# Kernel tuning notes

Measured on AMD Instinct MI355X. Metric: run time of the kernel, lower is better.

## Reference

```python
import jax, jax.numpy as jnp
from jax import lax

D_MODEL = 2048
BATCH = 4
SEQ = 2048
DEPTH = 2
DEC_BATCH = 128
DEC_SEQ = 4
PAST_LEN = 16384

HGRN_WIDTH = D_MODEL // 2
HGRN_HEAD_DIM = 128
HGRN_HEADS = HGRN_WIDTH // HGRN_HEAD_DIM
HGRN_CHUNK = 64
POOL_WIDTH = D_MODEL - HGRN_WIDTH
POOL_WINDOWS = (2, 4, 8, 16)
POOL_GROUPS = len(POOL_WINDOWS)
POOL_GROUP_DIM = POOL_WIDTH // POOL_GROUPS
POOL_BUF = max(POOL_WINDOWS) - 1
IN_PROJ_WIDTH = 4 * HGRN_WIDTH + POOL_WIDTH
PEER_HEADS = 8
PEER_N_KEYS = 128
PEER_N_EXPERTS = PEER_N_KEYS ** 2
PEER_TOPK = 16
PEER_QUERY_DIM = 256
PEER_HALF = PEER_QUERY_DIM // 2
PEER_BLOCK = 128
N_MOD = 6
EPS = 1e-6


def rmsnorm(x, g):
    xf = x.astype(jnp.float32)
    y = xf * lax.rsqrt(jnp.mean(xf * xf, axis=-1, keepdims=True) + EPS)
    return (y * g.astype(jnp.float32)).astype(x.dtype)


def modulate(x, shift, scale):
    return x * (1 + scale[:, None]) + shift[:, None]


def hgrn2_chunked(q, k, v, log_f, s0, chunk):
    dt = v.dtype
    B, T, H, DK = q.shape
    DV = v.shape[-1]
    n = -(-T // chunk)
    pad = n * chunk - T

    def prep(a):
        a = jnp.pad(a.astype(jnp.float32), ((0, 0), (0, pad), (0, 0), (0, 0)))
        return a.reshape(B, n, chunk, H, a.shape[-1]).swapaxes(0, 1)

    mask = jnp.tril(jnp.ones((chunk, chunk), dtype=bool))[None, :, :, None, None]

    def step(S, inp):
        qc, kc, vc, gc = inp
        G = jnp.cumsum(gc, axis=1)
        o_inter = jnp.einsum('bthk,bhkv->bthv', qc * jnp.exp(G), S)
        diff = G[:, :, None] - G[:, None, :]
        decay = jnp.exp(jnp.where(mask, diff, -jnp.inf))
        A = jnp.einsum('bthk,bshk,btshk->bths', qc, kc, decay)
        o_intra = jnp.einsum('bths,bshv->bthv', A, vc)
        g_end = G[:, -1]
        k_dec = kc * jnp.exp(g_end[:, None] - G)
        S_new = jnp.exp(g_end)[..., None] * S + jnp.einsum('bshk,bshv->bhkv', k_dec, vc)
        return S_new, o_inter + o_intra

    S_fin, o = lax.scan(step, s0.astype(jnp.float32), (prep(q), prep(k), prep(v), prep(log_f)))
    o = o.swapaxes(0, 1).reshape(B, n * chunk, H, DV)[:, :T]
    return o.astype(dt), S_fin.astype(s0.dtype)


def multiscale_pool(v, buf, start_pos):
    B, T, W = v.shape
    full = jnp.concatenate([buf.astype(v.dtype), v], axis=1)
    cs = jnp.pad(jnp.cumsum(full.astype(jnp.float32), axis=1), ((0, 0), (1, 0), (0, 0)))
    pos = start_pos + jnp.arange(T, dtype=jnp.int32)
    vf = v.astype(jnp.float32)
    outs = []
    for gi, w in enumerate(POOL_WINDOWS):
        sl = slice(gi * POOL_GROUP_DIM, (gi + 1) * POOL_GROUP_DIM)
        hi = cs[:, POOL_BUF + 1:POOL_BUF + 1 + T, sl]
        lo = cs[:, POOL_BUF + 1 - w:POOL_BUF + 1 - w + T, sl]
        cnt = jnp.minimum(w, pos + 1).astype(jnp.float32)
        outs.append((hi - lo) / cnt[None, :, None] - vf[..., sl])
    pooled = jnp.stack(outs, axis=2)
    return pooled, full[:, -POOL_BUF:]


def peer_ffn(h, wq, keys, u_tab, v_tab):
    B, T, D = h.shape
    N = B * T
    xt = h.reshape(N, D)
    qry = (xt @ wq).reshape(N, PEER_HEADS, 2, PEER_HALF).astype(jnp.float32)
    qry = qry * lax.rsqrt(jnp.mean(qry * qry, axis=-1, keepdims=True) + EPS)
    scores = jnp.einsum('nhpd,hpkd->nhpk', qry, keys.astype(jnp.float32))
    s1, i1 = lax.top_k(scores[:, :, 0], PEER_TOPK)
    s2, i2 = lax.top_k(scores[:, :, 1], PEER_TOPK)
    cand = (s1[..., :, None] + s2[..., None, :]).reshape(N, PEER_HEADS, PEER_TOPK * PEER_TOPK)
    cidx = (i1[..., :, None] * PEER_N_KEYS + i2[..., None, :]).reshape(N, PEER_HEADS, PEER_TOPK * PEER_TOPK)
    top_s, top_pos = lax.top_k(cand, PEER_TOPK)
    eidx = jnp.take_along_axis(cidx, top_pos, axis=-1)
    gate = jax.nn.softmax(top_s, axis=-1).astype(h.dtype)
    nb = -(-N // PEER_BLOCK)
    pad = nb * PEER_BLOCK - N
    xb = jnp.pad(xt, ((0, pad), (0, 0))).reshape(nb, PEER_BLOCK, D)
    eb = jnp.pad(eidx, ((0, pad), (0, 0), (0, 0))).reshape(nb, PEER_BLOCK, PEER_HEADS, PEER_TOPK)
    gb = jnp.pad(gate, ((0, pad), (0, 0), (0, 0))).reshape(nb, PEER_BLOCK, PEER_HEADS, PEER_TOPK)

    def block(args):
        xs, es, gs = args
        u = u_tab[es]
        a = jax.nn.gelu(jnp.einsum('bd,bhkd->bhk', xs, u), approximate=False) * gs
        return jnp.einsum('bhk,bhkd->bd', a, v_tab[es])

    out = lax.map(block, (xb, eb, gb)).reshape(nb * PEER_BLOCK, D)[:N]
    return out.reshape(B, T, D)


def hybrid_layer(x, c, hgrn_state, pool_buf, start_pos, lb, w_ada, b_ada, norm1_g, norm2_g,
                 w_in, w_out, hgrn_norm_g, pool_w, pool_b, pool_scale,
                 peer_wq, peer_keys, peer_u, peer_v):
    B, T, D = x.shape
    mod = jax.nn.silu(c) @ w_ada + b_ada
    sh1, sc1, g1, sh2, sc2, g2 = jnp.split(mod, N_MOD, axis=-1)
    h = modulate(rmsnorm(x, norm1_g), sh1, sc1)
    z = h @ w_in
    zq, zf, zi, zg, zp = jnp.split(
        z, [HGRN_WIDTH, 2 * HGRN_WIDTH, 3 * HGRN_WIDTH, 4 * HGRN_WIDTH], axis=-1)

    def heads(a):
        return a.reshape(B, T, HGRN_HEADS, HGRN_HEAD_DIM)

    q = jax.nn.silu(heads(zq))
    zf32 = heads(zf).astype(jnp.float32)
    lbh = lb.reshape(HGRN_HEADS, HGRN_HEAD_DIM).astype(jnp.float32)
    log_f = jnp.logaddexp(jnp.log(lbh), jnp.log1p(-lbh) + jax.nn.log_sigmoid(zf32))
    k = (1 - lbh) * jax.nn.sigmoid(-zf32)
    o, new_state = hgrn2_chunked(q, k, heads(zi), log_f, hgrn_state, min(HGRN_CHUNK, T))
    o_a = (rmsnorm(o, hgrn_norm_g) * jax.nn.silu(heads(zg))).reshape(B, T, HGRN_WIDTH)

    pooled, new_buf = multiscale_pool(zp, pool_buf, start_pos)
    pooled = pooled.astype(x.dtype)
    o_b = (jnp.einsum('btgi,gio->btgo', pooled, pool_w)
           + pool_b.reshape(POOL_GROUPS, POOL_GROUP_DIM)) * pool_scale.reshape(POOL_GROUPS, POOL_GROUP_DIM)
    o_b = o_b.reshape(B, T, POOL_WIDTH)

    mix = jnp.concatenate([o_a, o_b], axis=-1) @ w_out
    x = x + g1[:, None] * mix

    h2 = modulate(rmsnorm(x, norm2_g), sh2, sc2)
    x = x + g2[:, None] * peer_ffn(h2, peer_wq, peer_keys, peer_u, peer_v)
    return x, new_state, new_buf


def setup_inputs(seed: int = 0) -> dict:
    key = jax.random.key(seed)
    ks = jax.random.split(key, 24)

    def nrm(k, shape, scale):
        return jax.random.normal(k, shape, jnp.float32) * scale

    D = D_MODEL
    return {
        "x_prompt": nrm(ks[0], (BATCH, SEQ, D), 1.0),
        "x_sample": nrm(ks[1], (DEC_BATCH, DEC_SEQ, D), 1.0),
        "c_prompt": nrm(ks[2], (BATCH, D), 1.0),
        "c_sample": nrm(ks[3], (DEC_BATCH, D), 1.0),
        "state_hgrn": nrm(ks[4], (DEPTH, DEC_BATCH, HGRN_HEADS, HGRN_HEAD_DIM, HGRN_HEAD_DIM), 0.2),
        "state_pool": nrm(ks[5], (DEPTH, DEC_BATCH, POOL_BUF, POOL_WIDTH), 1.0),
        "w_ada": nrm(ks[6], (DEPTH, D, N_MOD * D), 0.5 * D ** -0.5),
        "b_ada": nrm(ks[7], (DEPTH, N_MOD * D), 0.01),
        "norm1_g": 1.0 + nrm(ks[8], (DEPTH, D), 0.02),
        "norm2_g": 1.0 + nrm(ks[9], (DEPTH, D), 0.02),
        "w_in": nrm(ks[10], (DEPTH, D, IN_PROJ_WIDTH), D ** -0.5),
        "w_out": nrm(ks[11], (DEPTH, D, D), D ** -0.5),
        "lb_logits": nrm(ks[12], (DEPTH, HGRN_WIDTH), 1.0),
        "hgrn_norm_g": 1.0 + nrm(ks[13], (DEPTH, HGRN_HEAD_DIM), 0.02),
        "pool_w": nrm(ks[14], (DEPTH, POOL_GROUPS, POOL_GROUP_DIM, POOL_GROUP_DIM), POOL_GROUP_DIM ** -0.5),
        "pool_b": nrm(ks[15], (DEPTH, POOL_WIDTH), 0.01),
        "pool_scale": 1.0 + nrm(ks[16], (DEPTH, POOL_WIDTH), 0.02),
        "peer_wq": nrm(ks[17], (DEPTH, D, PEER_HEADS * PEER_QUERY_DIM), D ** -0.5),
        "peer_keys": nrm(ks[18], (DEPTH, PEER_HEADS, 2, PEER_N_KEYS, PEER_HALF), PEER_HALF ** -0.5),
        "peer_u": nrm(ks[19], (DEPTH, PEER_N_EXPERTS, D), D ** -0.5),
        "peer_v": nrm(ks[20], (DEPTH, PEER_N_EXPERTS, D), PEER_HEADS ** -0.5),
        "final_g": 1.0 + nrm(ks[21], (D,), 0.02),
        "w_ada_final": nrm(ks[22], (D, 2 * D), 0.5 * D ** -0.5),
        "b_ada_final": nrm(ks[23], (2 * D,), 0.01),
    }


def reference(x_prompt, x_sample, c_prompt, c_sample, state_hgrn, state_pool,
              w_ada, b_ada, norm1_g, norm2_g, w_in, w_out, lb_logits, hgrn_norm_g,
              pool_w, pool_b, pool_scale, peer_wq, peer_keys, peer_u, peer_v,
              final_g, w_ada_final, b_ada_final):
    lb_all = jnp.cumsum(jax.nn.softmax(lb_logits.astype(jnp.float32), axis=0), axis=0)
    lb_all = lb_all - lb_all[0:1]

    zero_state = jnp.zeros((BATCH, HGRN_HEADS, HGRN_HEAD_DIM, HGRN_HEAD_DIM), x_prompt.dtype)
    zero_buf = jnp.zeros((BATCH, POOL_BUF, POOL_WIDTH), x_prompt.dtype)

    xp, xs = x_prompt, x_sample
    sp_list, bp_list, ss_list, bs_list = [], [], [], []
    for l in range(DEPTH):
        w = (lb_all[l], w_ada[l], b_ada[l], norm1_g[l], norm2_g[l], w_in[l], w_out[l],
             hgrn_norm_g[l], pool_w[l], pool_b[l], pool_scale[l],
             peer_wq[l], peer_keys[l], peer_u[l], peer_v[l])
        xp, sp, bp = hybrid_layer(xp, c_prompt, zero_state, zero_buf, 0, *w)
        xs, ss, bs = hybrid_layer(xs, c_sample, state_hgrn[l], state_pool[l], PAST_LEN, *w)
        sp_list.append(sp)
        bp_list.append(bp)
        ss_list.append(ss)
        bs_list.append(bs)

    def final_norm(x, c):
        mod = jax.nn.silu(c) @ w_ada_final + b_ada_final
        sh, sc = jnp.split(mod, 2, axis=-1)
        return modulate(rmsnorm(x, final_g), sh, sc)

    y_prompt = final_norm(xp, c_prompt)
    y_sample = final_norm(xs, c_sample)
    return (y_prompt, y_sample, jnp.stack(sp_list), jnp.stack(bp_list), jnp.stack(ss_list), jnp.stack(bs_list))
```

## Files before the change

### kernel.hip

```cpp
#ifndef HIPEMU
#include <hip/hip_runtime.h>
#include <cstdio>
#endif
#include <stdint.h>

#ifndef CFG_PB
#define CFG_PB 4
#define CFG_SEQ 2048
#define CFG_DB 128
#endif

#ifdef HIPEMU
#define DEV inline
#define LAS
#define READLANE_I(v, l) emu_readlane((v), (l))
#define READLANE_F(v, l) emu_readlane_f((v), (l))
#define MFMA_BF16(a, b, c) emu_mfma_bf16_16x16x32((a), (b), (c))
#define MFMA_F32(a, b, c) emu_mfma_f32_16x16x4((a), (b), (c))
#define __expf expf
#define __logf logf
#else
#define DEV __device__ __forceinline__
#define LAS __attribute__((address_space(3)))
#define READLANE_I(v, l) __builtin_amdgcn_readlane((v), (l))
// ... 575 lines not shown
        u32x2* oin = (u32x2*)(p.hg_oin + (size_t)unit * 64 * 128);
#pragma unroll
        for (int tt = 0; tt < 4; ++tt) {
            f32x4 acc = (f32x4){0.f, 0.f, 0.f, 0.f};
#pragma unroll
            for (int ks = 0; ks < 2; ++ks) {
                const bf16x8 a = *(const bf16x8*)(Ab + (16 * tt + c16) * VS + 32 * ks + 8 * g);
                const bf16x8 bb = *(const bf16x8*)(Vt + (16 * w + c16) * VS + 32 * ks + 8 * g);
                acc = MFMA_BF16(a, bb, acc);
            }
            oin[(tt * 8 + w) * 64 + lane] = (u32x2){pack2(acc[0], acc[1]), pack2(acc[2], acc[3])};
        }
        u32x2* ds = (u32x2*)(p.hg_ds + (size_t)unit * 128 * 128);
#pragma unroll
        for (int vt = 0; vt < 8; ++vt) {
            f32x4 acc = (f32x4){0.f, 0.f, 0.f, 0.f};
#pragma unroll
            for (int ks = 0; ks < 2; ++ks) {
                const bf16x8 a = *(const bf16x8*)(Kdt + (16 * w + c16) * VS + 32 * ks + 8 * g);
                const bf16x8 bb = *(const bf16x8*)(Vt + (16 * vt + c16) * VS + 32 * ks + 8 * g);
                acc = MFMA_BF16(a, bb, acc);
            }
            ds[(w * 8 + vt) * 64 + lane] = (u32x2){pack2(acc[0], acc[1]), pack2(acc[2], acc[3])};
        }
    }
    __syncthreads();
}

DEV void hgrn_scan_unit(const Params& p, int l, int su) {
    using namespace hg;
    const int tid = threadIdx.x, lane = tid & 63, w = tid >> 6, g = lane >> 4, c16 = lane & 15;
    const int vt = su % 8, bh = su / 8, b = bh / HH, h = bh % HH;
    f32x4 S = (f32x4){0.f, 0.f, 0.f, 0.f};
    for (int c = 0; c < NCHUNK; ++c) {
        const size_t unit = (size_t)bh * NCHUNK + c;
        u32x2 sw; sw.x = pack2(S[0], S[1]); sw.y = pack2(S[2], S[3]);
        *(u32x2*)(p.hg_sc + (unit * 128 + 16 * vt + c16) * 128 + 16 * w + 4 * g) = sw;
        const u32x2 dw = ((const u32x2*)(p.hg_ds + unit * 128 * 128))[(w * 8 + vt) * 64 + lane]; const f32x4 d = (f32x4){lo16(dw.x), hi16(dw.x), lo16(dw.y), hi16(dw.y)};
        const f32x4 gm = *(const f32x4*)(p.hg_gam + unit * HD + 16 * w + 4 * g);
        S = S * gm + d;
    }
    float* so = p.out + OFF_HP + ((size_t)(l * PB + b) * HH + h) * HD * HD;
#pragma unroll
    for (int r = 0; r < 4; ++r) so[(size_t)(16 * w + 4 * g + r) * HD + 16 * vt + c16] = S[r];
}

DEV void hgrn_post_unit(const Params& p, int l, int unit, unsigned char* lds) {
    using namespace hg;
    const int tid = threadIdx.x, lane = tid & 63, w = tid >> 6, g = lane >> 4, c16 = lane & 15;
    const int c = unit % NCHUNK, bh = unit / NCHUNK, b = bh / HH, h = bh % HH;
    float* Ob = (float*)lds;
    const size_t row0 = (size_t)b * SEQ + c * 64;
    const u32x2* oin = (const u32x2*)(p.hg_oin + (size_t)unit * 64 * 128);
    f32x4 acc[4];
#pragma unroll
    for (int tt = 0; tt < 4; ++tt) { const u32x2 ow = oin[(tt * 8 + w) * 64 + lane]; acc[tt] = (f32x4){lo16(ow.x), hi16(ow.x), lo16(ow.y), hi16(ow.y)}; }
    if (c > 0) {
        bf16x8 bfr[4];
#pragma unroll
        for (int ks = 0; ks < 4; ++ks) bfr[ks] = *(const bf16x8*)(p.hg_sc + ((size_t)unit * 128 + 16 * w + c16) * 128 + 32 * ks + 8 * g);
#pragma unroll
        for (int tt = 0; tt < 4; ++tt)
#pragma unroll
            for (int ks = 0; ks < 4; ++ks) { const bf16x8 a = *(const bf16x8*)(p.hg_qh + (row0 + 16 * tt + c16) * 1024 + h * HD + 32 * ks + 8 * g); acc[tt] = MFMA_BF16(a, bfr[ks], acc[tt]); }
    }
#pragma unroll
    for (int tt = 0; tt < 4; ++tt)
#pragma unroll
        for (int r = 0; r < 4; ++r) Ob[(16 * tt + 4 * g + r) * OS + 16 * w + c16] = acc[tt][r];
    __syncthreads();
    {
        const int t = tid >> 3, part = tid & 7; const size_t row = row0 + t;
        float ov[16]; float ss = 0.f;
#pragma unroll
        for (int q = 0; q < 4; ++q) { const f32x4 x = *(const f32x4*)(Ob + t * OS + 16 * part + 4 * q); ov[4 * q] = x[0]; ov[4 * q + 1] = x[1]; ov[4 * q + 2] = x[2]; ov[4 * q + 3] = x[3];
            ss += x[0] * x[0] + x[1] * x[1] + x[2] * x[2] + x[3] * x[3]; }
        ss += __shfl_xor(ss, 1); ss += __shfl_xor(ss, 2); ss += __shfl_xor(ss, 4);
        const float rstd = rsqrtf(ss * (1.0f / HD) + EPS);
        const bf16_t* zg = p.z + row * ZW + 3072 + h * HD + 16 * part;
        const u32x4 za = *(const u32x4*)zg, zc = *(const u32x4*)(zg + 8);
        const unsigned zw[8] = {za.x, za.y, za.z, za.w, zc.x, zc.y, zc.z, zc.w};
        const float* gn = p.hgrn_norm_g + l * HD + 16 * part;
        unsigned ow[8];
#pragma unroll
        for (int q = 0; q < 8; ++q) { const float a0 = ov[2 * q] * rstd * gn[2 * q] * siluf_(lo16(zw[q])), a1 = ov[2 * q + 1] * rstd * gn[2 * q + 1] * siluf_(hi16(zw[q])); ow[q] = pack2(a0, a1); }
        bf16_t* dst = p.cat + row * D + h * HD + 16 * part;
        *(u32x4*)dst = (u32x4){ow[0], ow[1], ow[2], ow[3]}; *(u32x4*)(dst + 8) = (u32x4){ow[4], ow[5], ow[6], ow[7]};
    }
    __syncthreads();
}

DEV void hgrn_sample_unit(const Params& p, int l, int unit, unsigned char* lds) {
    const int tid = threadIdx.x, lane = tid & 63, w = tid >> 6;
    const int b = unit / HH, h = unit % HH;
    float* fS = (float*)lds; float* kS = fS + 512; float* qS = kS + 512; float* vS = qS + 512; float* red = vS + 512; float* part = red + 4 * 4 * 128;
    const int r0 = NP + b * DSEQ;
    {
        const int t = tid >> 7, kk = tid & 127; const bf16_t* zr = p.z + (size_t)(r0 + t) * ZW + h * HD + kk;
        float lbv = 0.f; if (l > 0) lbv = sigmoidf_(p.lb_logits[HH * HD + h * HD + kk] - p.lb_logits[h * HD + kk]);
        const float zq = bf2f(zr[0]), zf = fminf(fmaxf(bf2f(zr[1024]), -80.f), 80.f), zi = bf2f(zr[2048]);
        const float e = __expf(-zf), sg = 1.0f / (1.0f + e);
        fS[tid] = lbv + (1.0f - lbv) * sg; kS[tid] = (1.0f - lbv) * (e * sg); qS[tid] = siluf_(zq); vS[tid] = zi;
    }
    const int v = tid & 127, kq = tid >> 7;
    const float* s0 = p.state_hgrn + ((size_t)(l * DB + b) * HH + h) * HD * HD + (size_t)(32 * kq) * HD + v;
    float S[32];
#pragma unroll
    for (int i = 0; i < 32; ++i) S[i] = s0[(size_t)i * HD];
    __syncthreads();
#pragma unroll
    for (int t = 0; t < 4; ++t) {
        const float vv = vS[t * 128 + v]; float po = 0.f;
#pragma unroll
// ... 76 lines not shown
#define MBCNT(mask) __builtin_popcountll((mask) & ((1ull << emu_lane()) - 1ull))
#define POPC64(m) __builtin_popcountll(m)
#else
#define MBCNT(mask) ((int)__builtin_amdgcn_mbcnt_hi((unsigned)((mask) >> 32), __builtin_amdgcn_mbcnt_lo((unsigned)(mask), 0u)))
#define POPC64(m) __popcll(m)
#endif
DEV unsigned fkey(float f) { const unsigned u = __float_as_uint(f); return u ^ ((unsigned)((int)u >> 31) | 0x80000000u); }
DEV unsigned long long lowest_n_bits(unsigned long long m, int n) { unsigned long long r = 0ull; while (n > 0 && m) { const unsigned long long b = m & (~m + 1ull); r |= b; m ^= b; --n; } return r; }
#ifdef HIPEMU
#define DPPU_XOR1(v) __shfl((v), emu_lane() ^ 1)
#define DPPU_XOR2(v) __shfl((v), emu_lane() ^ 2)
#define DPPU_HMIRROR(v) __shfl((v), (emu_lane() & ~7) | (7 - (emu_lane() & 7)))
#else
template <int CTRL> DEV unsigned dpp_u(unsigned v) { return (unsigned)__builtin_amdgcn_update_dpp(0, (int)v, CTRL, 0xf, 0xf, true); }
#define DPPU_XOR1(v) dpp_u<0xB1>(v)
#define DPPU_XOR2(v) dpp_u<0x4E>(v)
#define DPPU_HMIRROR(v) dpp_u<0x141>(v)
#endif
template <int GL> DEV unsigned group_sum(unsigned c) { c += DPPU_XOR1(c); c += DPPU_XOR2(c); if (GL == 8) c += DPPU_HMIRROR(c); return c; }
template <int GL> DEV unsigned group_or(unsigned c) { c |= DPPU_XOR1(c); c |= DPPU_XOR2(c); if (GL == 8) c |= DPPU_HMIRROR(c); return c; }
template <int GL> DEV float group_maxf(float v) { v = fmaxf(v, DPP_XOR1(v)); v = fmaxf(v, DPP_XOR2(v)); if (GL == 8) v = fmaxf(v, DPP_HMIRROR(v)); return v; }
template <int GL> DEV float group_sumf(float v) { v += DPP_XOR1(v); v += DPP_XOR2(v); if (GL == 8) v += DPP_HMIRROR(v); return v; }
DEV unsigned bytesum(unsigned w) { return (w * 0x01010101u) >> 24; }
template <int GL> DEV unsigned group_excl_prefix(unsigned c, int sub) {
    const unsigned sh = 8u * (unsigned)(sub & 3);
    unsigned wlo = (GL == 4 || sub < 4) ? (c << sh) : 0u, whi = (GL == 8 && sub >= 4) ? (c << sh) : 0u;
    wlo = group_or<GL>(wlo);
    unsigned r;
    if (GL == 4) r = bytesum(wlo & ((1u << sh) - 1u));
    else { whi = group_or<GL>(whi); r = sub < 4 ? bytesum(wlo & ((1u << sh) - 1u)) : bytesum(wlo) + bytesum(whi & ((1u << sh) - 1u)); }
    return r;
}
DEV float fkey_inv(unsigned k) { return __uint_as_float((k & 0x80000000u) ? (k ^ 0x80000000u) : ~k); }
template <int GL> DEV unsigned group_top16(const unsigned (&k)[32], bool active, int sub, unsigned& pos0) {
    unsigned mxk = 0u;
#pragma unroll
    for (int i = 0; i < 32; ++i) mxk = k[i] > mxk ? k[i] : mxk;
    { unsigned o = DPPU_XOR1(mxk); mxk = o > mxk ? o : mxk; o = DPPU_XOR2(mxk); mxk = o > mxk ? o : mxk; if (GL == 8) { o = DPPU_HMIRROR(mxk); mxk = o > mxk ? o : mxk; } }
    unsigned L0 = mxk > 0x01000000u ? mxk - 0x01000000u : 0u, c0 = 0u;
#pragma unroll
    for (int i = 0; i < 32; ++i) c0 += (k[i] > L0) ? 1u : 0u;
    c0 = group_sum<GL>(c0);
    unsigned L = c0 > 16u ? L0 + 1u : 0u, R = active ? mxk : 0u, cR = 0u;
    if (!active) L = 0u;
    if (c0 == 16u && active) { L = L0; R = L0; cR = 16u; }
    for (;;) {
        if (__ballot(L < R) == 0ull) break;
        const unsigned mid = L + ((R - L) >> 1);
        unsigned c = 0u;
#pragma unroll
        for (int i = 0; i < 32; ++i) c += (k[i] > mid) ? 1u : 0u;
        c = group_sum<GL>(c);
        const bool le = c <= 16u, hit = c == 16u;
        R = le ? mid : R; cR = le ? c : cR; L = hit ? mid : (le ? L : mid + 1u);
    }
    unsigned mask = 0u;
#pragma unroll
    for (int i = 0; i < 32; ++i) mask |= (k[i] > R) ? (1u << i) : 0u;
    const unsigned need = 16u - cR;
    if (__ballot(active && need > 0u) != 0ull) {
        unsigned eqm = 0u;
#pragma unroll
        for (int i = 0; i < 32; ++i) eqm |= (k[i] == R) ? (1u << i) : 0u;
        const unsigned eqc = (unsigned)__builtin_popcount(eqm), before = group_excl_prefix<GL>(eqc, sub);
        unsigned take = need > before ? need - before : 0u; if (take > eqc) take = eqc;
        if (!active) take = 0u;
        while (take > 0u) { const unsigned b = eqm & (~eqm + 1u); mask |= b; eqm ^= b; --take; }
    }
    if (!active) mask = 0u;
    pos0 = group_excl_prefix<GL>((unsigned)__builtin_popcount(mask), sub);
    return mask;
}
constexpr int SEL_NT = 4;
constexpr int SEL_RS = 144;
DEV void select_step(const Params& p, int l, int tt0, int tstride, int ntile, int h, unsigned char* lds, const bf16x8 (&kh)[2][4], const bf16x8 (&kl)[2][4]) {
    const int tid = threadIdx.x, lane = tid & 63, w = tid >> 6, g = lane >> 4, c16 = lane & 15;
    constexpr int NTK = SEL_NT * 16;
    constexpr int QRS = 264;
    bf16_t* qh = (bf16_t*)lds;
    bf16_t* ql = qh + NTK * QRS;
    float* sc = (float*)(ql + NTK * QRS);
    float* ts = sc + 2 * NTK * SEL_RS;
    int* ti = (int*)(ts + 2 * NTK * 16);
#pragma unroll
    for (int k = 0; k < SEL_NT; ++k) {
        const int tk = tid >> 5, part = tid & 31; const int tok = (tt0 + k * tstride) * 16 + tk;
        f32x4 a = (f32x4){0.f, 0.f, 0.f, 0.f}, b2 = a;
        if (k < ntile && tok < NTOK) { const float* q = p.qry + (size_t)tok * D + h * 256 + part * 8; a = *(const f32x4*)q; b2 = *(const f32x4*)(q + 4); }
        float ss = a[0] * a[0] + a[1] * a[1] + a[2] * a[2] + a[3] * a[3] + b2[0] * b2[0] + b2[1] * b2[1] + b2[2] * b2[2] + b2[3] * b2[3];
        ss += __shfl_xor(ss, 1); ss += __shfl_xor(ss, 2); ss += __shfl_xor(ss, 4); ss += __shfl_xor(ss, 8);
        const float rn = rsqrtf(ss * (1.0f / 128.0f) + EPS);
        const float v[8] = {a[0] * rn, a[1] * rn, a[2] * rn, a[3] * rn, b2[0] * rn, b2[1] * rn, b2[2] * rn, b2[3] * rn};
        unsigned hi[4], lo[4];
#pragma unroll
        for (int j = 0; j < 4; ++j) { hi[j] = pack2(v[2 * j], v[2 * j + 1]); lo[j] = pack2(v[2 * j] - lo16(hi[j]), v[2 * j + 1] - hi16(hi[j])); }
        *(u32x4*)(qh + (k * 16 + tk) * QRS + part * 8) = (u32x4){hi[0], hi[1], hi[2], hi[3]}; *(u32x4*)(ql + (k * 16 + tk) * QRS + part * 8) = (u32x4){lo[0], lo[1], lo[2], lo[3]};
    }
    __syncthreads();
    for (int k = 0; k < ntile; ++k) {
#pragma unroll
        for (int ph = 0; ph < 2; ++ph) {
            f32x4 acc = (f32x4){0.f, 0.f, 0.f, 0.f};
#pragma unroll
            for (int ks = 0; ks < 4; ++ks) {
                const bf16x8 ah = *(const bf16x8*)(qh + (k * 16 + c16) * QRS + ph * 128 + 32 * ks + 8 * g), al = *(const bf16x8*)(ql + (k * 16 + c16) * QRS + ph * 128 + 32 * ks + 8 * g);
                acc = MFMA_BF16(al, kh[ph][ks], acc); acc = MFMA_BF16(ah, kl[ph][ks], acc); acc = MFMA_BF16(ah, kh[ph][ks], acc);
            }
            const int kidx = 16 * w + c16;
#pragma unroll
            for (int r = 0; r < 4; ++r) sc[(ph * NTK + k * 16 + 4 * g + r) * SEL_RS + (kidx >> 5) * 36 + (kidx & 31)] = acc[r];
        }
    }
    __syncthreads();
    {
        const int row = tid >> 2, sub = tid & 3; const bool active = ((row % NTK) >> 4) < ntile;
        unsigned k[32];
#pragma unroll
        for (int i4 = 0; i4 < 8; ++i4) { const f32x4 v = *(const f32x4*)(sc + row * SEL_RS + sub * 36 + 4 * i4); k[4 * i4] = fkey(v[0]); k[4 * i4 + 1] = fkey(v[1]); k[4 * i4 + 2] = fkey(v[2]); k[4 * i4 + 3] = fkey(v[3]); }
        unsigned pos; const unsigned mask = group_top16<4>(k, active, sub, pos);
#pragma unroll
        for (int i = 0; i < 32; ++i) if ((mask >> i) & 1u) { if (pos < 16u) { ts[row * 16 + pos] = fkey_inv(k[i]); ti[row * 16 + pos] = 32 * sub + i; } ++pos; }
    }
    __syncthreads();
    {
        const int tk = tid >> 3, sub = tid & 7; const bool active = (tk >> 4) < ntile; const int tok = (tt0 + (tk >> 4) * tstride) * 16 + (tk & 15);
        const float s1a = ts[tk * 16 + 2 * sub], s1b = ts[tk * 16 + 2 * sub + 1];
        unsigned k[32];
#pragma unroll
        for (int j4 = 0; j4 < 4; ++j4) { const f32x4 s2 = *(const f32x4*)(ts + (NTK + tk) * 16 + 4 * j4);
#pragma unroll
            for (int j = 0; j < 4; ++j) { k[4 * j4 + j] = fkey(s1a + s2[j]); k[16 + 4 * j4 + j] = fkey(s1b + s2[j]); } }
        unsigned pos; const unsigned mask = group_top16<8>(k, active, sub, pos);
        const int i1a = ti[tk * 16 + 2 * sub], i1b = ti[tk * 16 + 2 * sub + 1];
        int i2v[16];
#pragma unroll
        for (int j4 = 0; j4 < 4; ++j4) { const u32x4 t4 = *(const u32x4*)(ti + (NTK + tk) * 16 + 4 * j4); i2v[4 * j4] = (int)t4.x; i2v[4 * j4 + 1] = (int)t4.y; i2v[4 * j4 + 2] = (int)t4.z; i2v[4 * j4 + 3] = (int)t4.w; }
        u32x2* lst = (u32x2*)sc;
#pragma unroll
        for (int i = 0; i < 32; ++i) if ((mask >> i) & 1u) { if (pos < 16u) lst[tk * 16 + pos] = (u32x2){__float_as_uint(fkey_inv(k[i])), (unsigned)((i < 16 ? i1a : i1b) * 128 + i2v[i & 15])}; ++pos; }
    }
    __syncthreads();
#pragma unroll
    for (int r = 0; r < NTK / 32; ++r) {
        const int tk = (tid >> 4) + 32 * r, slot = tid & 15; const int tok = (tt0 + (tk >> 4) * tstride) * 16 + (tk & 15);
        const u32x2 en = ((const u32x2*)sc)[tk * 16 + slot];
        const float v = __uint_as_float(en.x); const int e = (int)en.y;
        float mx = v; mx = fmaxf(mx, DPP_XOR1(mx)); mx = fmaxf(mx, DPP_XOR2(mx)); mx = fmaxf(mx, DPP_HMIRROR(mx)); mx = fmaxf(mx, DPP_RMIRROR(mx));
        const float ex = __expf(v - mx);
        float sm = ex; sm += DPP_XOR1(sm); sm += DPP_XOR2(sm); sm += DPP_HMIRROR(sm); sm += DPP_RMIRROR(sm);
        if ((tk >> 4) < ntile && tok < NTOK) { const size_t o = (size_t)tok * 128 + h * 16 + slot;
            p.eidx[o] = (unsigned short)e; p.gate[o] = ex / sm * p.sv[l * NE + e]; p.iscu[o] = p.su[l * NE + e]; }
    }
    __syncthreads();
}
DEV void phase_select(const Params& p, int l, unsigned char* lds) {
    const int ntt = (NTOK + 15) / 16, lane = threadIdx.x & 63, w = threadIdx.x >> 6, g = lane >> 4, c16 = lane & 15;
    const bool fixed = (gridDim.x % 8u) == 0u;
    const int nq = fixed ? (int)(gridDim.x >> 3) : 1;
    for (int hh = 0; hh < (fixed ? 1 : 8); ++hh) {
        const int h = fixed ? (int)(blockIdx.x & 7) : hh;
        bf16x8 kh[2][4], kl[2][4];
#pragma unroll
        for (int ph = 0; ph < 2; ++ph)
#pragma unroll
            for (int ks = 0; ks < 4; ++ks) { const float* kr = p.peer_keys + ((size_t)((l * 8 + h) * 2 + ph) * 128 + 16 * w + c16) * 128 + 32 * ks + 8 * g;
                const f32x4 a = *(const f32x4*)kr, b2 = *(const f32x4*)(kr + 4); const float v[8] = {a[0], a[1], a[2], a[3], b2[0], b2[1], b2[2], b2[3]};
                u32x4 hi, lo; unsigned hw[4], lw[4];
#pragma unroll
                for (int j = 0; j < 4; ++j) { hw[j] = pack2(v[2 * j], v[2 * j + 1]); lw[j] = pack2(v[2 * j] - lo16(hw[j]), v[2 * j + 1] - hi16(hw[j])); }
                hi = (u32x4){hw[0], hw[1], hw[2], hw[3]}; lo = (u32x4){lw[0], lw[1], lw[2], lw[3]};
                kh[ph][ks] = __builtin_bit_cast(bf16x8, hi); kl[ph][ks] = __builtin_bit_cast(bf16x8, lo); }
        const int first = fixed ? (int)(blockIdx.x >> 3) : (int)blockIdx.x, stride = fixed ? nq : (int)gridDim.x;
        for (int tt0 = first; tt0 < ntt; tt0 += SEL_NT * stride) {
            int ntile = 0;
#pragma unroll
            for (int k = 0; k < SEL_NT; ++k) if (tt0 + k * stride < ntt) ntile = k + 1;
            select_step(p, l, tt0, stride, ntile, h, lds, kh, kl);
        }
    }
}

constexpr int PEER_TB = 272;
struct PeerDeal { int xs_first, xs_step, t_begin, t_end; };
DEV PeerDeal peer_deal() {
// ... 17 lines not shown
    for (int t0 = dl.t_begin; t0 < dl.t_end; t0 += PEER_TB) {
        const int nb = dl.t_end - t0 < PEER_TB ? dl.t_end - t0 : PEER_TB;
        for (int ch = 0; ch < 2; ++ch) {
            const int c0 = 256 * xs + 128 * ch + 16 * j8;
            const unsigned char* Us = U + (size_t)(2 * xs + ch) * NE * 128 + 16 * j8;
            PeerTok nx; if (w < nb) peer_fetch_u(p, t0 + w, c0, g8, nx);
            for (int tk = w; tk < nb; tk += 8) {
                const int t = t0 + tk;
                const PeerTok cu = nx;
                const unsigned ew[8] = {cu.e0.x, cu.e0.y, cu.e0.z, cu.e0.w, cu.e1.x, cu.e1.y, cu.e1.z, cu.e1.w}; unsigned ev[16];
#pragma unroll
                for (int i = 0; i < 8; ++i) { ev[2 * i] = ew[i] & 0xffffu; ev[2 * i + 1] = ew[i] >> 16; }
                u32x4 q[16];
#pragma unroll
                for (int i = 0; i < 16; ++i) q[i] = *(const u32x4*)(Us + (size_t)ev[i] * 128);
                if (tk + 8 < nb) peer_fetch_u(p, t + 8, c0, g8, nx);
                const u32x4 ha = cu.ha, hb = cu.hb;
                const f32x2 hf[8] = {{lo16(ha.x), hi16(ha.x)}, {lo16(ha.y), hi16(ha.y)}, {lo16(ha.z), hi16(ha.z)}, {lo16(ha.w), hi16(ha.w)}, {lo16(hb.x), hi16(hb.x)}, {lo16(hb.y), hi16(hb.y)}, {lo16(hb.z), hi16(hb.z)}, {lo16(hb.w), hi16(hb.w)}};
                float ps[16];
#pragma unroll
                for (int i = 0; i < 16; ++i) { f32x2 dq[8]; fp8x16_dec2(q[i], dq); f32x2 a = dq[0] * hf[0];
#pragma unroll
                    for (int k = 1; k < 8; ++k) a = __builtin_elementwise_fma(dq[k], hf[k], a);
                    ps[i] = a[0] + a[1]; }
                float q8[8], q4[4], q2[2];
#pragma unroll
                for (int k = 0; k < 8; ++k) { const float keep = b2 ? ps[8 + k] : ps[k], send = b2 ? ps[k] : ps[8 + k]; q8[k] = keep + DPP_HMIRROR(send); }
#pragma unroll
                for (int k = 0; k < 4; ++k) { const float keep = b1 ? q8[4 + k] : q8[k], send = b1 ? q8[k] : q8[4 + k]; q4[k] = keep + DPP_XOR2(send); }
#pragma unroll
                for (int k = 0; k < 2; ++k) { const float keep = b0 ? q4[2 + k] : q4[k], send = b0 ? q4[k] : q4[2 + k]; q2[k] = keep + DPP_XOR1(send); }
                float* lrow = lp + tk * 128 + 16 * g8 + 2 * j8;
                if (ch == 0) { lrow[0] = q2[0]; lrow[1] = q2[1]; }
                else { const size_t o = (size_t)t * 128 + 16 * g8 + 2 * j8;
                    float* dst = p.part + ((size_t)t * 8 + xs) * 128 + 16 * g8 + 2 * j8;
                    dst[0] = (q2[0] + lrow[0]) * p.iscu[o]; dst[1] = (q2[1] + lrow[1]) * p.iscu[o + 1]; }
            }
        }
    }
}
DEV void phase_peer_c(const Params& p) {
    const size_t n = (size_t)NTOK * 128, gs = (size_t)gridDim.x * 512;
    for (size_t i = (size_t)blockIdx.x * 512 + threadIdx.x; i < n; i += gs) {
        const size_t t = i >> 7; const int pr = (int)(i & 127); float sacc = 0.f;
#pragma unroll
        for (int x = 0; x < 8; ++x) sacc += p.part[(t * 8 + x) * 128 + pr];
        p.ab16[i] = (bf16_t)f2bf(gelu_erf(sacc) * p.gate[i]);
    }
}
struct PeerTokV { u32x4 e0, e1, a0, a1; f32x2 x1, g2; };
DEV void peer_fetch_v(const Params& p, int l, int t, int col, int g8, PeerTokV& k) {
    const u32x4* ep = (const u32x4*)(p.eidx + (size_t)t * 128 + 16 * g8); k.e0 = ep[0]; k.e1 = ep[1];
    const u32x4* ap = (const u32x4*)(p.ab16 + (size_t)t * 128 + 16 * g8); k.a0 = ap[0]; k.a1 = ap[1];
    k.x1 = *(const f32x2*)(p.xa + (size_t)t * D + col); k.g2 = *(const f32x2*)(p.modbuf + (size_t)tok_batch(t) * MODW + l * NMOD + 5 * D + col);
}
DEV void phase_peer_v(const Params& p, int l, unsigned char* lds) {
    const int lane = threadIdx.x & 63, w = threadIdx.x >> 6, j8 = lane & 7, g8 = lane >> 3;
    const bool b3 = (g8 & 1) != 0, b4 = (g8 & 2) != 0, b5 = (g8 & 4) != 0;
    const PeerDeal dl = peer_deal();
    const unsigned char* V = p.v8 + (size_t)l * NE * D;
    for (int xs = dl.xs_first; xs < 8; xs += dl.xs_step)
        for (int ch = 0; ch < 2; ++ch) {
            const int c0 = 256 * xs + 128 * ch + 16 * j8, col = c0 + (b3 ? 8 : 0) + (b4 ? 4 : 0) + (b5 ? 2 : 0);
            const unsigned char* Vs = V + (size_t)(2 * xs + ch) * NE * 128 + 16 * j8;
            PeerTokV nx; if (dl.t_begin + w < dl.t_end) peer_fetch_v(p, l, dl.t_begin + w, col, g8, nx);
            for (int t = dl.t_begin + w; t < dl.t_end; t += 8) {
                const PeerTokV cu = nx;
                const unsigned ew[8] = {cu.e0.x, cu.e0.y, cu.e0.z, cu.e0.w, cu.e1.x, cu.e1.y, cu.e1.z, cu.e1.w}; unsigned ev[16];
#pragma unroll
                for (int i = 0; i < 8; ++i) { ev[2 * i] = ew[i] & 0xffffu; ev[2 * i + 1] = ew[i] >> 16; }
                u32x4 q[16];
#pragma unroll
                for (int i = 0; i < 16; ++i) q[i] = *(const u32x4*)(Vs + (size_t)ev[i] * 128);
                if (t + 8 < dl.t_end) peer_fetch_v(p, l, t + 8, col, g8, nx);
                const unsigned aw[8] = {cu.a0.x, cu.a0.y, cu.a0.z, cu.a0.w, cu.a1.x, cu.a1.y, cu.a1.z, cu.a1.w}; float av[16];
#pragma unroll
                for (int i = 0; i < 8; ++i) { av[2 * i] = lo16(aw[i]); av[2 * i + 1] = hi16(aw[i]); }
                f32x2 acc2[8];
#pragma unroll
                for (int k = 0; k < 8; ++k) acc2[k] = (f32x2){0.f, 0.f};
// ... 128 lines not shown
    }
    if (IN(1)) { LOADP(); phase_convert(p, lds, 1); GRID_BAR(); }
#define LAYER(l) do { \
        constexpr int base = 2 + 12 * (l); \
        if (IN(base + 0)) { for (int rep = 0; rep < DUP_N(base + 0); ++rep) { LOADP(); phase_norm(p, (l) == 0 ? p.x_prompt : p.xb, (l) == 0 ? p.x_sample : p.xb + (size_t)NP * D, p.norm1_g + (l) * D, (l) * NMOD + 0 * D, (l) * NMOD + 1 * D, p.hA, nullptr); GRID_BAR(); } } \
        if (IN(base + 1)) { for (int rep = 0; rep < DUP_N(base + 1); ++rep) { LOADP(); \
            pg8::Gemm g{p.hA, p.wt_in + (size_t)(l) * ZW * D, MPAD, ZW, D}; pg8::StaticOrder S; S.init(MPAD, ZW, gridDim.x, blockIdx.x); \
            pg8::EpiBf16 E{p.z, ZW}; \
            pg8::gemm_phase<pg8::EpiBf16, pg8::StaticOrder>(GLDS, g, S, E); } } \
        if (IN(base + 1)) { LOADP(); phase_tbl_slot(p, (l)); GRID_BAR(); } \
        if (IN(base + 2)) { for (int rep = 0; rep < DUP_N(base + 2); ++rep) { LOADP(); phase_mix1(p, (l), lds); GRID_BAR(); } } \
        if (IN(base + 3)) { for (int rep = 0; rep < DUP_N(base + 3); ++rep) { LOADP(); phase_mix2(p, (l)); GRID_BAR(); } } \
        if (IN(base + 4)) { LOADP(); phase_mix3(p, (l), lds); } \
        if (IN(base + 4)) { LOADP(); \
            pg8::Gemm g{p.pooled, p.wt_pool + (size_t)(l) * 1024 * 256, 4 * MPAD, 1024, 256}; pg8::PoolOrder S{(int)gridDim.x, (int)(gridDim.x - 1 - blockIdx.x)}; \
            pg8::EpiPool E{p.cat, p.pool_b + (l) * PW, p.pool_scale + (l) * PW}; \
            pg8::gemm_phase<pg8::EpiPool, pg8::PoolOrder>(GLDS, g, S, E); \
            GRID_BAR(); } \
        if (IN(base + 5)) { for (int rep = 0; rep < DUP_N(base + 5); ++rep) { LOADP(); \
            pg8::Gemm g{p.cat, p.wt_out + (size_t)(l) * D * D, MBIG, D, D}; pg8::StaticOrder S; S.init(MBIG, D, gridDim.x, blockIdx.x); \
            pg8::EpiResid E{(l) == 0 ? p.x_prompt : p.xb, (l) == 0 ? p.x_sample : p.xb + (size_t)NP * D, p.modbuf + (l) * NMOD + 2 * D, p.xa}; \
            pg8::gemm_phase<pg8::EpiResid, pg8::StaticOrder>(GLDS, g, S, E); \
            { SmallResid sf{E.xlo, E.xhi, E.gmod, E.out}; small_gemm(p.cat, p.wt_out + (size_t)(l) * D * D, D, lds, sf); } \
            GRID_BAR(); } } \
        if (IN(base + 6)) { for (int rep = 0; rep < DUP_N(base + 6); ++rep) { LOADP(); phase_norm(p, p.xa, p.xa + (size_t)NP * D, p.norm2_g + (l) * D, (l) * NMOD + 3 * D, (l) * NMOD + 4 * D, p.hB, nullptr); GRID_BAR(); } } \
        if (IN(base + 7)) { for (int rep = 0; rep < DUP_N(base + 7); ++rep) { LOADP(); \
            pg8::Gemm g{p.hB, p.wt_q + (size_t)(l) * D * D, MBIG, D, D}; pg8::StaticOrder S; S.init(MBIG, D, gridDim.x, blockIdx.x); \
            pg8::EpiF32 E{p.qry, D}; \
            pg8::gemm_phase<pg8::EpiF32, pg8::StaticOrder>(GLDS, g, S, E); \
            { SmallF32 sf{p.qry}; small_gemm(p.hB, p.wt_q + (size_t)(l) * D * D, D, lds, sf); } \
            GRID_BAR(); } } \
        if (IN(base + 8)) { for (int rep = 0; rep < DUP_N(base + 8); ++rep) { LOADP(); phase_select(p, (l), lds); GRID_BAR(); } } \
        if (IN(base + 9)) { for (int rep = 0; rep < DUP_N(base + 9); ++rep) { LOADP(); phase_peer_u(p, (l), lds); GRID_BAR(); } } \
        if (IN(base + 10)) { LOADP(); phase_peer_c(p); GRID_BAR(); } \
        if (IN(base + 11)) { for (int rep = 0; rep < DUP_N(base + 11); ++rep) { LOADP(); phase_peer_v(p, (l), lds); GRID_BAR(); } } \
    } while (0)
    LAYER(0);
    LAYER(1);
    if (IN(26)) { LOADP(); phase_norm(p, p.xb, p.xb + (size_t)NP * D, p.final_g, 2 * NMOD, 2 * NMOD + D, nullptr, p.out + OFF_Y); }
#undef LAYER
#undef IN
#undef GRID_BAR
#undef GLDS
#undef LOADP
}

struct WsLayout { size_t bar, modbuf, csil, wt_ada, wt_in, wt_out, wt_q, wt_pool, u8, v8, su, sv, iscu, part, hg_oin, hg_ds, hg_gam, hg_qh, hg_sc, hA, hB, z, pooled, cat, xa, xb, qry, eidx, gate, ab16, end; };
static WsLayout ws_layout() {
    WsLayout L; size_t o = 0;
    auto take = [&](size_t bytes) { const size_t r = o; o += (bytes + 255) & ~(size_t)255; return r; };
    L.bar = take(16384);
    L.modbuf = take((size_t)256 * MODW * 4);
    L.csil = take((size_t)256 * D * 2);
    L.wt_ada = take((size_t)MODW * D * 2);
    L.wt_in = take((size_t)2 * ZW * D * 2);
    L.wt_out = take((size_t)2 * D * D * 2);
    L.wt_q = take((size_t)2 * D * D * 2);
    L.wt_pool = take((size_t)2 * 1024 * 256 * 2);
    L.u8 = take((size_t)2 * NE * D);
    L.v8 = take((size_t)2 * NE * D);
    L.su = take((size_t)2 * NE * 4);
    L.sv = take((size_t)2 * NE * 4);
    L.iscu = take((size_t)MPAD * 128 * 4);
    L.part = take((size_t)MPAD * 8 * 128 * 4);
    L.hg_oin = take((size_t)hg::NUNIT * 64 * 128 * 2);
    L.hg_ds = take((size_t)hg::NUNIT * 128 * 128 * 2);
    L.hg_gam = take((size_t)hg::NUNIT * 128 * 4);
// ... 57 lines not shown
```

Before: 2.464 ms.

## Prune product-key candidates, batch HGRN scan loads, defer expert scale application

The HGRN chunk scan now loads 16 chunks of decay and delta data before running the serial recurrence, and the post unit issues all of its global loads before the MFMAs. The PEER select step sorts each sub-key top-16 list with a DPP row-rank, then scores only the 56 candidate pairs (i,j) with (i+1)(j+1)<=16 instead of all 256 pairs. The per-expert u/v scales move from select and peer_u into the peer_c combine pass, which removes the iscu buffer traffic. The changes are meant to hide load latency, cut top-k work and reduce memory traffic, at the cost of more registers, extra LDS syncs and a candidate table that thread 0 builds in every step.

```diff
diff --git a/kernel.hip b/kernel.hip
--- a/kernel.hip
+++ b/kernel.hip
@@ -631,13 +631,19 @@
     const int tid = threadIdx.x, lane = tid & 63, w = tid >> 6, g = lane >> 4, c16 = lane & 15;
     const int vt = su % 8, bh = su / 8, b = bh / HH, h = bh % HH;
     f32x4 S = (f32x4){0.f, 0.f, 0.f, 0.f};
-    for (int c = 0; c < NCHUNK; ++c) {
-        const size_t unit = (size_t)bh * NCHUNK + c;
-        u32x2 sw; sw.x = pack2(S[0], S[1]); sw.y = pack2(S[2], S[3]);
-        *(u32x2*)(p.hg_sc + (unit * 128 + 16 * vt + c16) * 128 + 16 * w + 4 * g) = sw;
-        const u32x2 dw = ((const u32x2*)(p.hg_ds + unit * 128 * 128))[(w * 8 + vt) * 64 + lane]; const f32x4 d = (f32x4){lo16(dw.x), hi16(dw.x), lo16(dw.y), hi16(dw.y)};
-        const f32x4 gm = *(const f32x4*)(p.hg_gam + unit * HD + 16 * w + 4 * g);
-        S = S * gm + d;
+    constexpr int CB = NCHUNK < 16 ? NCHUNK : 16;
+    static_assert(NCHUNK % CB == 0, "chunk batch");
+    for (int c0 = 0; c0 < NCHUNK; c0 += CB) {
+        u32x2 dw[CB]; f32x4 gm[CB];
+#pragma unroll
+        for (int i = 0; i < CB; ++i) { const size_t unit = (size_t)bh * NCHUNK + c0 + i;
+            dw[i] = ((const u32x2*)(p.hg_ds + unit * 128 * 128))[(w * 8 + vt) * 64 + lane]; gm[i] = *(const f32x4*)(p.hg_gam + unit * HD + 16 * w + 4 * g); }
+#pragma unroll
+        for (int i = 0; i < CB; ++i) { const size_t unit = (size_t)bh * NCHUNK + c0 + i;
+            u32x2 sw; sw.x = pack2(S[0], S[1]); sw.y = pack2(S[2], S[3]);
+            *(u32x2*)(p.hg_sc + (unit * 128 + 16 * vt + c16) * 128 + 16 * w + 4 * g) = sw;
+            const f32x4 d = (f32x4){lo16(dw[i].x), hi16(dw[i].x), lo16(dw[i].y), hi16(dw[i].y)};
+            S = S * gm[i] + d; }
     }
     float* so = p.out + OFF_HP + ((size_t)(l * PB + b) * HH + h) * HD * HD;
 #pragma unroll
@@ -651,17 +657,28 @@
     float* Ob = (float*)lds;
     const size_t row0 = (size_t)b * SEQ + c * 64;
     const u32x2* oin = (const u32x2*)(p.hg_oin + (size_t)unit * 64 * 128);
+    u32x2 ow[4];
+#pragma unroll
+    for (int tt = 0; tt < 4; ++tt) ow[tt] = oin[(tt * 8 + w) * 64 + lane];
+    bf16x8 bfr[4], af[4][4];
+    if (c > 0) {
+#pragma unroll
+        for (int ks = 0; ks < 4; ++ks) bfr[ks] = *(const bf16x8*)(p.hg_sc + ((size_t)unit * 128 + 16 * w + c16) * 128 + 32 * ks + 8 * g);
+#pragma unroll
+        for (int tt = 0; tt < 4; ++tt)
+#pragma unroll
+            for (int ks = 0; ks < 4; ++ks) af[tt][ks] = *(const bf16x8*)(p.hg_qh + (row0 + 16 * tt + c16) * 1024 + h * HD + 32 * ks + 8 * g);
+    }
+    const bf16_t* zgp = p.z + (row0 + (tid >> 3)) * ZW + 3072 + h * HD + 16 * (tid & 7);
+    const u32x4 za = *(const u32x4*)zgp, zc = *(const u32x4*)(zgp + 8);
     f32x4 acc[4];
 #pragma unroll
-    for (int tt = 0; tt < 4; ++tt) { const u32x2 ow = oin[(tt * 8 + w) * 64 + lane]; acc[tt] = (f32x4){lo16(ow.x), hi16(ow.x), lo16(ow.y), hi16(ow.y)}; }
+    for (int tt = 0; tt < 4; ++tt) acc[tt] = (f32x4){lo16(ow[tt].x), hi16(ow[tt].x), lo16(ow[tt].y), hi16(ow[tt].y)};
     if (c > 0) {
-        bf16x8 bfr[4];
-#pragma unroll
-        for (int ks = 0; ks < 4; ++ks) bfr[ks] = *(const bf16x8*)(p.hg_sc + ((size_t)unit * 128 + 16 * w + c16) * 128 + 32 * ks + 8 * g);
 #pragma unroll
         for (int tt = 0; tt < 4; ++tt)
 #pragma unroll
-            for (int ks = 0; ks < 4; ++ks) { const bf16x8 a = *(const bf16x8*)(p.hg_qh + (row0 + 16 * tt + c16) * 1024 + h * HD + 32 * ks + 8 * g); acc[tt] = MFMA_BF16(a, bfr[ks], acc[tt]); }
+            for (int ks = 0; ks < 4; ++ks) acc[tt] = MFMA_BF16(af[tt][ks], bfr[ks], acc[tt]);
     }
 #pragma unroll
     for (int tt = 0; tt < 4; ++tt)
@@ -676,8 +693,6 @@
             ss += x[0] * x[0] + x[1] * x[1] + x[2] * x[2] + x[3] * x[3]; }
         ss += __shfl_xor(ss, 1); ss += __shfl_xor(ss, 2); ss += __shfl_xor(ss, 4);
         const float rstd = rsqrtf(ss * (1.0f / HD) + EPS);
-        const bf16_t* zg = p.z + row * ZW + 3072 + h * HD + 16 * part;
-        const u32x4 za = *(const u32x4*)zg, zc = *(const u32x4*)(zg + 8);
         const unsigned zw[8] = {za.x, za.y, za.z, za.w, zc.x, zc.y, zc.z, zc.w};
         const float* gn = p.hgrn_norm_g + l * HD + 16 * part;
         unsigned ow[8];
@@ -820,36 +835,36 @@
     return r;
 }
 DEV float fkey_inv(unsigned k) { return __uint_as_float((k & 0x80000000u) ? (k ^ 0x80000000u) : ~k); }
-template <int GL> DEV unsigned group_top16(const unsigned (&k)[32], bool active, int sub, unsigned& pos0) {
+template <int NK> DEV unsigned count_above(const unsigned (&k)[NK], unsigned t) {
+    unsigned c[4] = {0u, 0u, 0u, 0u};
+#pragma unroll
+    for (int i = 0; i < NK; ++i) c[i & 3] += (k[i] > t) ? 1u : 0u;
+    return (c[0] + c[1]) + (c[2] + c[3]);
+}
+template <int GL, int NK> DEV unsigned group_top16(const unsigned (&k)[NK], bool active, int sub, unsigned& pos0) {
     unsigned mxk = 0u;
 #pragma unroll
-    for (int i = 0; i < 32; ++i) mxk = k[i] > mxk ? k[i] : mxk;
+    for (int i = 0; i < NK; ++i) mxk = k[i] > mxk ? k[i] : mxk;
     { unsigned o = DPPU_XOR1(mxk); mxk = o > mxk ? o : mxk; o = DPPU_XOR2(mxk); mxk = o > mxk ? o : mxk; if (GL == 8) { o = DPPU_HMIRROR(mxk); mxk = o > mxk ? o : mxk; } }
-    unsigned L0 = mxk > 0x01000000u ? mxk - 0x01000000u : 0u, c0 = 0u;
-#pragma unroll
-    for (int i = 0; i < 32; ++i) c0 += (k[i] > L0) ? 1u : 0u;
-    c0 = group_sum<GL>(c0);
+    unsigned L0 = mxk > 0x01000000u ? mxk - 0x01000000u : 0u, c0 = group_sum<GL>(count_above<NK>(k, L0));
     unsigned L = c0 > 16u ? L0 + 1u : 0u, R = active ? mxk : 0u, cR = 0u;
     if (!active) L = 0u;
     if (c0 == 16u && active) { L = L0; R = L0; cR = 16u; }
     for (;;) {
         if (__ballot(L < R) == 0ull) break;
         const unsigned mid = L + ((R - L) >> 1);
-        unsigned c = 0u;
-#pragma unroll
-        for (int i = 0; i < 32; ++i) c += (k[i] > mid) ? 1u : 0u;
-        c = group_sum<GL>(c);
+        const unsigned c = group_sum<GL>(count_above<NK>(k, mid));
         const bool le = c <= 16u, hit = c == 16u;
         R = le ? mid : R; cR = le ? c : cR; L = hit ? mid : (le ? L : mid + 1u);
     }
     unsigned mask = 0u;
 #pragma unroll
-    for (int i = 0; i < 32; ++i) mask |= (k[i] > R) ? (1u << i) : 0u;
+    for (int i = 0; i < NK; ++i) mask |= (k[i] > R) ? (1u << i) : 0u;
     const unsigned need = 16u - cR;
     if (__ballot(active && need > 0u) != 0ull) {
         unsigned eqm = 0u;
 #pragma unroll
-        for (int i = 0; i < 32; ++i) eqm |= (k[i] == R) ? (1u << i) : 0u;
+        for (int i = 0; i < NK; ++i) eqm |= (k[i] == R) ? (1u << i) : 0u;
         const unsigned eqc = (unsigned)__builtin_popcount(eqm), before = group_excl_prefix<GL>(eqc, sub);
         unsigned take = need > before ? need - before : 0u; if (take > eqc) take = eqc;
         if (!active) take = 0u;
@@ -859,6 +874,15 @@
     pos0 = group_excl_prefix<GL>((unsigned)__builtin_popcount(mask), sub);
     return mask;
 }
+#ifdef HIPEMU
+template <int J> DEV unsigned row_bcast_u(unsigned v) { return __shfl(v, (emu_lane() & ~15) | J); }
+#else
+template <int J> DEV unsigned row_bcast_u(unsigned v) { return (unsigned)__builtin_amdgcn_update_dpp(0, (int)v, 0x150 + J, 0xf, 0xf, true); }
+#endif
+template <int J> struct RowRank { static DEV unsigned run(unsigned v, int l16) { const unsigned b = row_bcast_u<J>(v); return (((b > v) || (b == v && J < l16)) ? 1u : 0u) + RowRank<J - 1>::run(v, l16); } };
+template <> struct RowRank<-1> { static DEV unsigned run(unsigned, int) { return 0u; } };
+struct CandTab { unsigned char ij[56]; };
+DEV CandTab make_cand_tab() { CandTab t{}; int n = 0; for (int i = 0; i < 16; ++i) for (int j = 0; j < 16 / (i + 1); ++j) t.ij[n++] = (unsigned char)(i * 16 + j); for (; n < 56; ++n) t.ij[n] = 255; return t; }
 constexpr int SEL_NT = 4;
 constexpr int SEL_RS = 144;
 DEV void select_step(const Params& p, int l, int tt0, int tstride, int ntile, int h, unsigned char* lds, const bf16x8 (&kh)[2][4], const bf16x8 (&kl)[2][4]) {
@@ -870,6 +894,8 @@
     float* sc = (float*)(ql + NTK * QRS);
     float* ts = sc + 2 * NTK * SEL_RS;
     int* ti = (int*)(ts + 2 * NTK * 16);
+    unsigned char* ctab = (unsigned char*)(ti + 2 * NTK * 16);
+    if (tid == 0) { const CandTab t = make_cand_tab(); for (int n = 0; n < 56; ++n) ctab[n] = t.ij[n]; }
 #pragma unroll
     for (int k = 0; k < SEL_NT; ++k) {
         const int tk = tid >> 5, part = tid & 31; const int tok = (tt0 + k * tstride) * 16 + tk;
@@ -905,27 +931,32 @@
         unsigned k[32];
 #pragma unroll
         for (int i4 = 0; i4 < 8; ++i4) { const f32x4 v = *(const f32x4*)(sc + row * SEL_RS + sub * 36 + 4 * i4); k[4 * i4] = fkey(v[0]); k[4 * i4 + 1] = fkey(v[1]); k[4 * i4 + 2] = fkey(v[2]); k[4 * i4 + 3] = fkey(v[3]); }
-        unsigned pos; const unsigned mask = group_top16<4>(k, active, sub, pos);
+        unsigned pos; const unsigned mask = group_top16<4, 32>(k, active, sub, pos);
 #pragma unroll
         for (int i = 0; i < 32; ++i) if ((mask >> i) & 1u) { if (pos < 16u) { ts[row * 16 + pos] = fkey_inv(k[i]); ti[row * 16 + pos] = 32 * sub + i; } ++pos; }
     }
     __syncthreads();
     {
-        const int tk = tid >> 3, sub = tid & 7; const bool active = (tk >> 4) < ntile; const int tok = (tt0 + (tk >> 4) * tstride) * 16 + (tk & 15);
-        const float s1a = ts[tk * 16 + 2 * sub], s1b = ts[tk * 16 + 2 * sub + 1];
-        unsigned k[32];
-#pragma unroll
-        for (int j4 = 0; j4 < 4; ++j4) { const f32x4 s2 = *(const f32x4*)(ts + (NTK + tk) * 16 + 4 * j4);
-#pragma unroll
-            for (int j = 0; j < 4; ++j) { k[4 * j4 + j] = fkey(s1a + s2[j]); k[16 + 4 * j4 + j] = fkey(s1b + s2[j]); } }
-        unsigned pos; const unsigned mask = group_top16<8>(k, active, sub, pos);
-        const int i1a = ti[tk * 16 + 2 * sub], i1b = ti[tk * 16 + 2 * sub + 1];
-        int i2v[16];
-#pragma unroll
-        for (int j4 = 0; j4 < 4; ++j4) { const u32x4 t4 = *(const u32x4*)(ti + (NTK + tk) * 16 + 4 * j4); i2v[4 * j4] = (int)t4.x; i2v[4 * j4 + 1] = (int)t4.y; i2v[4 * j4 + 2] = (int)t4.z; i2v[4 * j4 + 3] = (int)t4.w; }
+        float v4[4]; int i4[4]; unsigned rk[4];
+#pragma unroll
+        for (int r = 0; r < (2 * NTK) / 32; ++r) { const int row = (tid >> 4) + 32 * r; v4[r] = ts[row * 16 + (tid & 15)]; i4[r] = ti[row * 16 + (tid & 15)]; }
+#pragma unroll
+        for (int r = 0; r < (2 * NTK) / 32; ++r) rk[r] = RowRank<15>::run(fkey(v4[r]), tid & 15);
+        __syncthreads();
+#pragma unroll
+        for (int r = 0; r < (2 * NTK) / 32; ++r) { const int row = (tid >> 4) + 32 * r; ts[row * 16 + rk[r]] = v4[r]; ti[row * 16 + rk[r]] = i4[r]; }
+    }
+    __syncthreads();
+    {
+        const int tk = tid >> 3, sub = tid & 7; const bool active = (tk >> 4) < ntile;
+        unsigned k[7]; unsigned cij[7];
+#pragma unroll
+        for (int q = 0; q < 7; ++q) { cij[q] = ctab[7 * sub + q]; const bool ok = cij[q] != 255u;
+            k[q] = ok ? fkey(ts[tk * 16 + (cij[q] >> 4)] + ts[(NTK + tk) * 16 + (cij[q] & 15u)]) : 0u; }
+        unsigned pos; const unsigned mask = group_top16<8, 7>(k, active, sub, pos);
         u32x2* lst = (u32x2*)sc;
 #pragma unroll
-        for (int i = 0; i < 32; ++i) if ((mask >> i) & 1u) { if (pos < 16u) lst[tk * 16 + pos] = (u32x2){__float_as_uint(fkey_inv(k[i])), (unsigned)((i < 16 ? i1a : i1b) * 128 + i2v[i & 15])}; ++pos; }
+        for (int q = 0; q < 7; ++q) if ((mask >> q) & 1u) { if (pos < 16u) lst[tk * 16 + pos] = (u32x2){__float_as_uint(fkey_inv(k[q])), (unsigned)(ti[tk * 16 + (cij[q] >> 4)] * 128 + ti[(NTK + tk) * 16 + (cij[q] & 15u)])}; ++pos; }
     }
     __syncthreads();
 #pragma unroll
@@ -937,7 +968,7 @@
         const float ex = __expf(v - mx);
         float sm = ex; sm += DPP_XOR1(sm); sm += DPP_XOR2(sm); sm += DPP_HMIRROR(sm); sm += DPP_RMIRROR(sm);
         if ((tk >> 4) < ntile && tok < NTOK) { const size_t o = (size_t)tok * 128 + h * 16 + slot;
-            p.eidx[o] = (unsigned short)e; p.gate[o] = ex / sm * p.sv[l * NE + e]; p.iscu[o] = p.su[l * NE + e]; }
+            p.eidx[o] = (unsigned short)e; p.gate[o] = ex / sm; }
     }
     __syncthreads();
 }
@@ -1021,20 +1052,19 @@
                 for (int k = 0; k < 2; ++k) { const float keep = b0 ? q4[2 + k] : q4[k], send = b0 ? q4[k] : q4[2 + k]; q2[k] = keep + DPP_XOR1(send); }
                 float* lrow = lp + tk * 128 + 16 * g8 + 2 * j8;
                 if (ch == 0) { lrow[0] = q2[0]; lrow[1] = q2[1]; }
-                else { const size_t o = (size_t)t * 128 + 16 * g8 + 2 * j8;
-                    float* dst = p.part + ((size_t)t * 8 + xs) * 128 + 16 * g8 + 2 * j8;
-                    dst[0] = (q2[0] + lrow[0]) * p.iscu[o]; dst[1] = (q2[1] + lrow[1]) * p.iscu[o + 1]; }
+                else { float* dst = p.part + ((size_t)t * 8 + xs) * 128 + 16 * g8 + 2 * j8; *(f32x2*)dst = (f32x2){q2[0] + lrow[0], q2[1] + lrow[1]}; }
             }
         }
     }
 }
-DEV void phase_peer_c(const Params& p) {
+DEV void phase_peer_c(const Params& p, int l) {
     const size_t n = (size_t)NTOK * 128, gs = (size_t)gridDim.x * 512;
     for (size_t i = (size_t)blockIdx.x * 512 + threadIdx.x; i < n; i += gs) {
         const size_t t = i >> 7; const int pr = (int)(i & 127); float sacc = 0.f;
+        const int e = p.eidx[i]; const float su = p.su[l * NE + e], sv = p.sv[l * NE + e], gt = p.gate[i];
 #pragma unroll
         for (int x = 0; x < 8; ++x) sacc += p.part[(t * 8 + x) * 128 + pr];
-        p.ab16[i] = (bf16_t)f2bf(gelu_erf(sacc) * p.gate[i]);
+        p.ab16[i] = (bf16_t)f2bf(gelu_erf(sacc * su) * gt * sv);
     }
 }
 struct PeerTokV { u32x4 e0, e1, a0, a1; f32x2 x1, g2; };
@@ -1229,7 +1259,7 @@
             GRID_BAR(); } } \
         if (IN(base + 8)) { for (int rep = 0; rep < DUP_N(base + 8); ++rep) { LOADP(); phase_select(p, (l), lds); GRID_BAR(); } } \
         if (IN(base + 9)) { for (int rep = 0; rep < DUP_N(base + 9); ++rep) { LOADP(); phase_peer_u(p, (l), lds); GRID_BAR(); } } \
-        if (IN(base + 10)) { LOADP(); phase_peer_c(p); GRID_BAR(); } \
+        if (IN(base + 10)) { LOADP(); phase_peer_c(p, (l)); GRID_BAR(); } \
         if (IN(base + 11)) { for (int rep = 0; rep < DUP_N(base + 11); ++rep) { LOADP(); phase_peer_v(p, (l), lds); GRID_BAR(); } } \
     } while (0)
     LAYER(0);
```

Measured after the change: 2.376 ms. 3.6% less time.
